# Optimization experiments

Measured on AMD Instinct MI355X. Metric: run time of the kernel, lower is better.

## Reference

```python
"""Hybrid decoder layer with parallel head groups (Hymba-style integration).

One layer = pre-RMSNorm -> ONE combined input projection whose columns are split
between two token mixers that read the same normalised input:
  * Conformer convolution group (512 channels): GLU -> causal depthwise conv (width 31)
    -> LayerNorm over channels -> swish (the final pointwise projection is the conv
    group's row block of the shared output projection)
  * Native-sparse-attention group (8 query heads x 64, 2 KV groups): compressed-block,
    selected-block top-k (gathered) and sliding-window branches, each with its own K/V,
    combined per head by sigmoid gates; ALiBi distance penalties in every branch.
Group outputs are concatenated -> ONE output projection -> residual add;
then pre-RMSNorm squared-ReLU MLP -> residual add; final RMSNorm.

Input  x: (BATCH, SEQ, D_MODEL) float32
Output  : (BATCH, SEQ, D_MODEL)
"""
import jax, jax.numpy as jnp
from jax import lax

D_MODEL = 1024
BATCH = 8
SEQ = 4096
DEPTH = 1

D_CONV = 512
CONV_WIDTH = 31
N_HEADS = 8
HEAD_DIM = 64
N_KV = 2
HPG = N_HEADS // N_KV
D_ATTN = N_HEADS * HEAD_DIM
D_KV = N_KV * HEAD_DIM
N_BRANCH = 3
D_IN = 2 * D_CONV + D_ATTN + 2 * N_BRANCH * D_KV + N_BRANCH * N_HEADS
CMP_BLOCK = 32
CMP_STRIDE = 16
CMP_HIDDEN = 256
SEL_BLOCK = 64
SEL_TOP = 16
WINDOW = 512
Q_CHUNK = 64
D_FF = 4 * D_MODEL
EPS = 1e-6
NEG = -1e30
FORCE = 1e30


def rmsnorm(x, g):
    xf = x.astype(jnp.float32)
    y = xf * lax.rsqrt(jnp.mean(xf * xf, axis=-1, keepdims=True) + EPS)
    return (y * g.astype(jnp.float32)).astype(x.dtype)


def layernorm(x, g, b):
    xf = x.astype(jnp.float32)
    mu = jnp.mean(xf, axis=-1, keepdims=True)
    var = jnp.mean(jnp.square(xf - mu), axis=-1, keepdims=True)
    y = (xf - mu) * lax.rsqrt(var + EPS)
    return (y * g.astype(jnp.float32) + b.astype(jnp.float32)).astype(x.dtype)


def alibi_slopes(n):
    return jnp.exp2(-8.0 * jnp.arange(1, n + 1, dtype=jnp.float32) / n)


def conformer_conv(u_val, u_gate, dw_w, dw_b, ln_g, ln_b):
    u = u_val * jax.nn.sigmoid(u_gate)
    y = lax.conv_general_dilated(
        u, dw_w.astype(u.dtype), window_strides=(1,), padding=[(CONV_WIDTH - 1, 0)],
        dimension_numbers=("NWC", "WIO", "NWC"), feature_group_count=D_CONV) + dw_b
    y = layernorm(y, ln_g, ln_b)
    return jax.nn.silu(y)


def compress(kv, pe, w1, w2):
    B, G, T, dh = kv.shape
    ch = kv.reshape(B, G, T // CMP_STRIDE, CMP_STRIDE, dh)
    blocks = jnp.concatenate([ch[:, :, :-1], ch[:, :, 1:]], axis=3) + pe
    flat = blocks.reshape(B, G, blocks.shape[2], CMP_BLOCK * dh)
    return jax.nn.gelu(flat @ w1) @ w2


def nsa_attention(q, k_cmp, v_cmp, k_sel, v_sel, k_win, v_win, gates,
                  ck_pe, ck_w1, ck_w2, cv_pe, cv_w1, cv_w2):
    B, G, _, T, dh = q.shape
    n_chunks = T // Q_CHUNK
    n_sel = T // SEL_BLOCK
    n_top = min(SEL_TOP, n_sel)
    kc = compress(k_cmp, ck_pe, ck_w1, ck_w2)
    vc = compress(v_cmp, cv_pe, cv_w1, cv_w2)
    n_cmp = kc.shape[2]
    c_idx = jnp.arange(n_cmp)
    cmp_pos = c_idx * CMP_STRIDE + (CMP_BLOCK - 1)
    j_idx = jnp.arange(n_sel)
    overlap = ((c_idx[:, None] * CMP_STRIDE < (j_idx[None, :] + 1) * SEL_BLOCK)
               & (c_idx[:, None] * CMP_STRIDE + CMP_BLOCK > j_idx[None, :] * SEL_BLOCK)
               ).astype(jnp.float32)
    kb = k_sel.reshape(B, G, n_sel, SEL_BLOCK, dh)
    vb = v_sel.reshape(B, G, n_sel, SEL_BLOCK, dh)
    kw = jnp.pad(k_win, ((0, 0), (0, 0), (WINDOW, 0), (0, 0)))
    vw = jnp.pad(v_win, ((0, 0), (0, 0), (WINDOW, 0), (0, 0)))
    slopes = alibi_slopes(N_HEADS).reshape(1, G, HPG, 1, 1)
    scale = HEAD_DIM ** -0.5
    bi = jnp.arange(B)[:, None, None, None]
    gi = jnp.arange(G)[None, :, None, None]

    def chunk(ci):
        q0 = ci * Q_CHUNK
        qc = lax.dynamic_slice_in_dim(q, q0, Q_CHUNK, axis=3) * scale
        gc = lax.dynamic_slice_in_dim(gates, q0, Q_CHUNK, axis=3)
        t = q0 + jnp.arange(Q_CHUNK)

        s = jnp.einsum("bghqd,bgcd->bghqc", qc, kc).astype(jnp.float32)
        dist = (t[:, None] - cmp_pos[None, :]).astype(jnp.float32)
        valid = dist >= 0
        s = jnp.where(valid, s - slopes * dist, NEG)
        p_cmp = jnp.where(valid, jax.nn.softmax(s, axis=-1), 0.0)
        o_cmp = jnp.einsum("bghqc,bgcd->bghqd", p_cmp, vc.astype(jnp.float32))

        imp = jnp.einsum("bghqc,cj->bgqj", p_cmp, overlap)
        jt = t // SEL_BLOCK
        future = j_idx[None, :] > jt[:, None]
        forced = ((j_idx[None, :] == 0) | (j_idx[None, :] == jt[:, None])
                  | (j_idx[None, :] == jt[:, None] - 1))
        imp = jnp.where(forced, FORCE, jnp.where(future, NEG, imp))
        _, idx = lax.top_k(imp, n_top)
        ks = kb[bi, gi, idx]
        vs = vb[bi, gi, idx]
        s_pos = idx[..., None] * SEL_BLOCK + jnp.arange(SEL_BLOCK)
        d = (t[None, None, :, None, None] - s_pos)[:, :, None].astype(jnp.float32)
        s = jnp.einsum("bghqd,bgqnkd->bghqnk", qc, ks).astype(jnp.float32)
        s = jnp.where(d >= 0, s - slopes[..., None] * d, NEG)
        s = s.reshape(B, G, HPG, Q_CHUNK, n_top * SEL_BLOCK)
        p_sel = jax.nn.softmax(s, axis=-1)
        o_sel = jnp.einsum("bghqm,bgqmd->bghqd", p_sel,
                           vs.reshape(B, G, Q_CHUNK, n_top * SEL_BLOCK, dh).astype(jnp.float32))

        kwc = lax.dynamic_slice_in_dim(kw, q0, WINDOW + Q_CHUNK, axis=2)
        vwc = lax.dynamic_slice_in_dim(vw, q0, WINDOW + Q_CHUNK, axis=2)
        w_pos = q0 - WINDOW + jnp.arange(WINDOW + Q_CHUNK)
        dw = (t[:, None] - w_pos[None, :]).astype(jnp.float32)
        valid_w = (dw >= 0) & (dw < WINDOW) & (w_pos >= 0)[None, :]
        s = jnp.einsum("bghqd,bgkd->bghqk", qc, kwc).astype(jnp.float32)
        s = jnp.where(valid_w, s - slopes * dw, NEG)
        p_win = jax.nn.softmax(s, axis=-1)
        o_win = jnp.einsum("bghqk,bgkd->bghqd", p_win, vwc.astype(jnp.float32))

        gf = gc.astype(jnp.float32)
        o = gf[..., 0:1] * o_cmp + gf[..., 1:2] * o_sel + gf[..., 2:3] * o_win
        return o.astype(q.dtype)

    outs = lax.map(chunk, jnp.arange(n_chunks))
    return outs.transpose(1, 0, 4, 2, 3, 5).reshape(B, T, N_HEADS * HEAD_DIM)


def hybrid_layer(x, norm1_g, w_in, dw_w, dw_b, cln_g, cln_b, ck_pe, ck_w1, ck_w2,
                 cv_pe, cv_w1, cv_w2, w_out, norm2_g, w_ff1, w_ff2):
    B, T, _ = x.shape
    h = rmsnorm(x, norm1_g)
    z = h @ w_in
    o1 = D_CONV
    o2 = 2 * D_CONV
    o3 = o2 + D_ATTN
    o4 = o3 + 2 * N_BRANCH * D_KV
    u_val, u_gate, q, kv, g = z[..., :o1], z[..., o1:o2], z[..., o2:o3], z[..., o3:o4], z[..., o4:]
    kv = kv.reshape(B, T, 2 * N_BRANCH, N_KV, HEAD_DIM).transpose(2, 0, 3, 1, 4)
    q = q.reshape(B, T, N_KV, HPG, HEAD_DIM).transpose(0, 2, 3, 1, 4)
    g = jax.nn.sigmoid(g).reshape(B, T, N_KV, HPG, N_BRANCH).transpose(0, 2, 3, 1, 4)
    conv_out = conformer_conv(u_val, u_gate, dw_w, dw_b, cln_g, cln_b)
    attn_out = nsa_attention(q, kv[0], kv[1], kv[2], kv[3], kv[4], kv[5], g,
                             ck_pe, ck_w1, ck_w2, cv_pe, cv_w1, cv_w2)
    x = x + jnp.concatenate([conv_out, attn_out], axis=-1) @ w_out
    h = rmsnorm(x, norm2_g)
    x = x + jnp.square(jax.nn.relu(h @ w_ff1)) @ w_ff2
    return x


def setup_inputs(seed: int = 0) -> dict:
    key = jax.random.key(seed)
    ks = jax.random.split(key, 20)
    L = DEPTH
    nrm = lambda k, shape, s: jax.random.normal(k, shape, jnp.float32) * s
    return {
        "x": jax.random.normal(ks[0], (BATCH, SEQ, D_MODEL), jnp.float32),
        "norm1_g": 1.0 + nrm(ks[1], (L, D_MODEL), 0.01),
        "w_in": nrm(ks[2], (L, D_MODEL, D_IN), D_MODEL ** -0.5),
        "dw_w": nrm(ks[3], (L, CONV_WIDTH, 1, D_CONV), CONV_WIDTH ** -0.5),
        "dw_b": nrm(ks[4], (L, D_CONV), 0.01),
        "cln_g": 1.0 + nrm(ks[5], (L, D_CONV), 0.01),
        "cln_b": nrm(ks[6], (L, D_CONV), 0.01),
        "ck_pe": nrm(ks[7], (L, CMP_BLOCK, HEAD_DIM), 0.1),
        "ck_w1": nrm(ks[8], (L, CMP_BLOCK * HEAD_DIM, CMP_HIDDEN), (CMP_BLOCK * HEAD_DIM) ** -0.5),
        "ck_w2": nrm(ks[9], (L, CMP_HIDDEN, HEAD_DIM), CMP_HIDDEN ** -0.5),
        "cv_pe": nrm(ks[10], (L, CMP_BLOCK, HEAD_DIM), 0.1),
        "cv_w1": nrm(ks[11], (L, CMP_BLOCK * HEAD_DIM, CMP_HIDDEN), (CMP_BLOCK * HEAD_DIM) ** -0.5),
        "cv_w2": nrm(ks[12], (L, CMP_HIDDEN, HEAD_DIM), CMP_HIDDEN ** -0.5),
        "w_out": nrm(ks[13], (L, D_CONV + D_ATTN, D_MODEL), (D_CONV + D_ATTN) ** -0.5),
        "norm2_g": 1.0 + nrm(ks[14], (L, D_MODEL), 0.01),
        "w_ff1": nrm(ks[15], (L, D_MODEL, D_FF), D_MODEL ** -0.5),
        "w_ff2": nrm(ks[16], (L, D_FF, D_MODEL), D_FF ** -0.5),
        "norm_f_g": 1.0 + nrm(ks[17], (D_MODEL,), 0.01),
    }


def reference(x, norm1_g, w_in, dw_w, dw_b, cln_g, cln_b, ck_pe, ck_w1, ck_w2,
              cv_pe, cv_w1, cv_w2, w_out, norm2_g, w_ff1, w_ff2, norm_f_g):
    for l in range(DEPTH):
        x = hybrid_layer(x, norm1_g[l], w_in[l], dw_w[l], dw_b[l], cln_g[l], cln_b[l],
                         ck_pe[l], ck_w1[l], ck_w2[l], cv_pe[l], cv_w1[l], cv_w2[l],
                         w_out[l], norm2_g[l], w_ff1[l], w_ff2[l])
    return rmsnorm(x, norm_f_g)
```

## Files before the change

### kernel.hip

```cpp
#include <hip/hip_runtime.h>
#include <hip/hip_cooperative_groups.h>
#include <cstdio>
namespace cg = cooperative_groups;

#define LAS __attribute__((address_space(3)))
#define DI __device__ __forceinline__
typedef unsigned short bf16_t;
typedef short bf16x8 __attribute__((ext_vector_type(8)));
typedef short s16x4 __attribute__((ext_vector_type(4)));
typedef float f32x4 __attribute__((ext_vector_type(4)));
typedef float f32x2 __attribute__((ext_vector_type(2)));
typedef float f32x16 __attribute__((ext_vector_type(16)));
typedef unsigned u32x4 __attribute__((ext_vector_type(4)));
typedef unsigned u32x2 __attribute__((ext_vector_type(2)));
typedef __bf16 bf16v2 __attribute__((ext_vector_type(2)));

constexpr float LOG2E = 1.4426950408889634f;
constexpr float EPSN = 1e-6f;
constexpr int LDS_BYTES = 147456;
constexpr int MTOK = 32768, TSEQ = 4096, DM = 1024, DFF = 4096;
constexpr float QSCALE = 0.125f * LOG2E;

constexpr size_t MiB = 1024 * 1024;
constexpr size_t XCD_BAR_WORDS_C = 3456;
// ... 474 lines not shown
  __syncthreads();
}

DI void p0_prologue(const Params& p, LAS unsigned char* lds) {
  const int tid = get_tid(), lane = tid & 63, wid = tid >> 6, G = gridDim.x, bx = blockIdx.x;
  unsigned char* ws = p.ws;
  {
    bf16_t* xb = (bf16_t*)(ws + OFF_XB); float* rs1 = (float*)(ws + OFF_RS1);
    for (int r0 = (bx * 8 + wid) * 4; r0 < MTOK; r0 += G * 32) {
      f32x4 a[4][2], c[4][2];
#pragma unroll
      for (int rr = 0; rr < 4; ++rr)
#pragma unroll
        for (int i = 0; i < 2; ++i) { const float* s = p.x + (size_t)(r0 + rr) * 1024 + (lane + 64 * i) * 8; a[rr][i] = __builtin_nontemporal_load((const f32x4*)s); c[rr][i] = __builtin_nontemporal_load((const f32x4*)(s + 4)); }
#pragma unroll
      for (int rr = 0; rr < 4; ++rr) {
        float ss = 0.f;
#pragma unroll
        for (int i = 0; i < 2; ++i) {
          const f32x4 av = a[rr][i], bv = c[rr][i];
          ss += (av[0] * av[0] + av[1] * av[1]) + (av[2] * av[2] + av[3] * av[3]) + (bv[0] * bv[0] + bv[1] * bv[1]) + (bv[2] * bv[2] + bv[3] * bv[3]);
          u32x4 w; w.x = pk2(av[0], av[1]); w.y = pk2(av[2], av[3]); w.z = pk2(bv[0], bv[1]); w.w = pk2(bv[2], bv[3]);
          *(u32x4*)(xb + (size_t)(r0 + rr) * 1024 + (lane + 64 * i) * 8) = w;
        }
        ss = wave_sum(ss);
        if (lane == 0) rs1[r0 + rr] = __builtin_amdgcn_rsqf(ss * (1.0f / 1024.0f) + EPSN);
      }
    }
  }
  { float* z = (float*)(ws + OFF_SSQ2); for (int i = bx * 512 + tid; i < 2 * MTOK; i += G * 512) z[i] = 0.f; }
  for (int pair = bx; pair < 256; pair += G) {
    LAS float* red = (LAS float*)lds;
    const int kv = pair >> 7, n = (pair & 127) * 2 + (tid & 1), ksl = tid >> 1;
    const float* pe = kv ? p.cv_pe : p.ck_pe; const float* w1 = kv ? p.cv_w1 : p.ck_w1;
    float s = 0.f;
#pragma unroll
    for (int k = 0; k < 8; ++k) s += pe[ksl * 8 + k] * w1[(size_t)(ksl * 8 + k) * 256 + n];
    s += __shfl_xor(s, 2); s += __shfl_xor(s, 4); s += __shfl_xor(s, 8); s += __shfl_xor(s, 16); s += __shfl_xor(s, 32);
    if (lane < 2) red[wid * 2 + lane] = s;
    __syncthreads();
    if (tid < 2) { float t = 0.f; for (int i = 0; i < 8; ++i) t += red[i * 2 + tid]; ((float*)(ws + OFF_CB1))[kv * 256 + (pair & 127) * 2 + tid] = t; }
    __syncthreads();
  }
  for (int job = bx; job < 3208; job += 2 * G) {
    const bool has_b = (job + G) < 3208;
    const TJob ta = transpose_job(p, job), tb = transpose_job(p, has_b ? job + G : job);
    transpose_pair(ta, tb, has_b, (LAS float*)lds);
  }
}

constexpr int USTR = 1040;
constexpr int YSTR = 516;
constexpr int C_WOFF = 66560;
DI void conv_load_taps(const Params& p, LAS unsigned char* lds) {
  LAS float* Wp = (LAS float*)(lds + C_WOFF);
  for (int idx = get_tid(); idx < 32 * 256; idx += 512) {
    const int w = idx >> 8, cp = idx & 255;
    f32x2 t = (f32x2){0.f, 0.f};
    if (w < 31) t = *(const f32x2*)(p.dw_w + w * 512 + 2 * cp);
    *(LAS f32x2*)(Wp + ((w >> 2) * 256 + cp) * 8 + (w & 3) * 2) = t;
  }
}
DI void conv_tile(const Params& p, LAS unsigned char* lds, int tile) {
  const int tid = get_tid(), lane = tid & 63, wid = tid >> 6;
  const int b = tile >> 7, t0 = (tile & 127) * 32;
  const bf16_t* uv = (const bf16_t*)(p.ws + OFF_B);
  bf16_t* cat = (bf16_t*)(p.ws + OFF_CAT);
  LAS unsigned char* U = lds; LAS float* Y = (LAS float*)lds;
  const LAS float* Wp = (const LAS float*)(lds + C_WOFF);
  {
    u32x4 vv[8], gv[8];
#pragma unroll
    for (int it = 0; it < 8; ++it) {
      const int idx = tid + 512 * it, row = idx >> 6, ch = idx & 63, t = t0 - 30 + row;
      const int tc = t < 0 ? 0 : (row < 62 ? t : t0);
      const size_t m = (size_t)b * 4096 + tc;
      vv[it] = *(const u32x4*)(uv + m * 1024 + ch * 8); gv[it] = *(const u32x4*)(uv + m * 1024 + 512 + ch * 8);
    }
#pragma unroll
    for (int it = 0; it < 8; ++it) {
      const int idx = tid + 512 * it, row = idx >> 6, ch = idx & 63, t = t0 - 30 + row;
      u32x4 w = (u32x4){0u, 0u, 0u, 0u};
      if (t >= 0 && row < 62) {
#pragma unroll
        for (int j = 0; j < 4; ++j) {
          const float v0 = __uint_as_float(vv[it][j] << 16), v1 = __uint_as_float(vv[it][j] & 0xffff0000u), g0 = __uint_as_float(gv[it][j] << 16), g1 = __uint_as_float(gv[it][j] & 0xffff0000u);
          w[j] = pk2(v0 * sigmoidf_(g0), v1 * sigmoidf_(g1));
        }
      }
      if (row < 63) *(LAS u32x4*)(U + row * USTR + ch * 16) = w;
    }
  }
  __syncthreads();
  const int half = tid >> 8, cp = tid & 255;
  float a0[16], a1[16];
  {
    const f32x2 bias = *(const f32x2*)(p.dw_b + 2 * cp);
#pragma unroll
    for (int o = 0; o < 16; ++o) { a0[o] = bias.x; a1[o] = bias.y; }
#pragma unroll
    for (int og = 0; og < 2; ++og) {
      const LAS unsigned char* ub = U + (half * 16 + og * 8) * USTR + cp * 4;
#pragma unroll 1
      for (int w4 = 0; w4 < 8; ++w4) {
        const f32x4 wa = *(const LAS f32x4*)(Wp + (w4 * 256 + cp) * 8), wb = *(const LAS f32x4*)(Wp + (w4 * 256 + cp) * 8 + 4);
        const float wt0[4] = {wa[0], wa[2], wb[0], wb[2]}, wt1[4] = {wa[1], wa[3], wb[1], wb[3]};
        float u0[11], u1[11];
#pragma unroll
        for (int r = 0; r < 11; ++r) { const unsigned uu = *(const LAS unsigned*)(ub + (w4 * 4 + r) * USTR); u0[r] = __uint_as_float(uu << 16); u1[r] = __uint_as_float(uu & 0xffff0000u); }
#pragma unroll
        for (int o = 0; o < 8; ++o)
#pragma unroll
          for (int k = 0; k < 4; ++k) { a0[og * 8 + o] += u0[o + k] * wt0[k]; a1[og * 8 + o] += u1[o + k] * wt1[k]; }
      }
    }
  }
  __syncthreads();
#pragma unroll
  for (int o = 0; o < 16; ++o) *(LAS f32x2*)(Y + (half * 16 + o) * YSTR + 2 * cp) = (f32x2){a0[o], a1[o]};
  __syncthreads();
  {
    const f32x4 g0 = *(const f32x4*)(p.cln_g + lane * 8), g1 = *(const f32x4*)(p.cln_g + lane * 8 + 4), b0 = *(const f32x4*)(p.cln_b + lane * 8), b1 = *(const f32x4*)(p.cln_b + lane * 8 + 4);
#pragma unroll
    for (int i = 0; i < 4; ++i) {
      const int tok = wid * 4 + i;
      const f32x4 y0 = *(const LAS f32x4*)(Y + tok * YSTR + lane * 8), y1 = *(const LAS f32x4*)(Y + tok * YSTR + lane * 8 + 4);
      float s = (y0[0] + y0[1]) + (y0[2] + y0[3]) + (y1[0] + y1[1]) + (y1[2] + y1[3]);
      s = wave_sum(s);
      const float mu = s * (1.0f / 512.0f);
      const f32x4 d0 = y0 - mu, d1 = y1 - mu;
      float q = (d0[0] * d0[0] + d0[1] * d0[1]) + (d0[2] * d0[2] + d0[3] * d0[3]) + (d1[0] * d1[0] + d1[1] * d1[1]) + (d1[2] * d1[2] + d1[3] * d1[3]);
      q = wave_sum(q);
      const float rstd = __builtin_amdgcn_rsqf(q * (1.0f / 512.0f) + EPSN);
      f32x4 o0 = d0 * rstd * g0 + b0, o1 = d1 * rstd * g1 + b1;
#pragma unroll
      for (int j = 0; j < 4; ++j) { o0[j] = o0[j] * sigmoidf_(o0[j]); o1[j] = o1[j] * sigmoidf_(o1[j]); }
      u32x4 w; w.x = pk2(o0[0], o0[1]); w.y = pk2(o0[2], o0[3]); w.z = pk2(o1[0], o1[1]); w.w = pk2(o1[2], o1[3]);
      *(u32x4*)(cat + ((size_t)b * 4096 + t0 + tok) * 1024 + lane * 8) = w;
    }
  }
  __syncthreads();
}

constexpr int KVSTR = 144;
constexpr int VSTR = 144;
constexpr int A_GRP = 4 * 64 * KVSTR;
constexpr int A_KOFF = 0, A_VOFF = 2 * 64 * KVSTR;
constexpr int A_SLAB = 2 * A_GRP;
constexpr int SLAB_FLOATS = 32 * 65;
constexpr int A_SEL = A_SLAB + 8 * SLAB_FLOATS * 4;
constexpr int A_OR = A_SEL + 512;
constexpr int A_CNT = A_OR + 16;
constexpr int A_NXT = A_CNT + 32;
static_assert(A_NXT + 32 <= LDS_BYTES - 16, "attention LDS map");

DI void group_sync(LAS unsigned* cnt, unsigned& tgt, int lane) {
  tgt += 4u;
  __builtin_amdgcn_fence(__ATOMIC_RELEASE, "workgroup");
  if (lane == 0) __hip_atomic_fetch_add(cnt, 1u, __ATOMIC_RELAXED, __HIP_MEMORY_SCOPE_WORKGROUP);
  while ((int)(__hip_atomic_load(cnt, __ATOMIC_RELAXED, __HIP_MEMORY_SCOPE_WORKGROUP) - tgt) < 0) __builtin_amdgcn_s_sleep(0);
  __builtin_amdgcn_fence(__ATOMIC_ACQUIRE, "workgroup");
}

constexpr float ATT_THR = 8.0f;
template <int KIND, bool MASKED>
DI void attn_scores(LAS unsigned char* kbuf, int jc, const bf16x8 (&qf)[4], float slope2, float sc, int tq, int jt, unsigned long long mymask, float mref, f32x16 (&S)[2], int q, int h) {
  float base2; int kmin = -1, kmax = 64;
  if (KIND <= 1) {
    const int lim = 64 * jt + tq - 31 - 1024 * jc - 64 * h;
    base2 = -slope2 * (float)lim - mref; kmax = lim >> 4;
  } else {
    base2 = slope2 * (float)(64 * (jc - jt) + 4 * h - tq) - mref;
    if (MASKED && jc == jt) kmax = tq - 4 * h;
    if (MASKED && KIND == 3 && jc == jt - 8) kmin = tq - 4 * h;
    if (KIND == 2) base2 = ((mymask >> jc) & 1ull) ? base2 : -1e30f;
  }
  bf16x8 kf[2][4];
#pragma unroll
  for (int kb = 0; kb < 2; ++kb)
#pragma unroll
    for (int ks = 0; ks < 4; ++ks) kf[kb][ks] = *(const LAS bf16x8*)(kbuf + (32 * kb + q) * KVSTR + 32 * ks + 16 * h);
  __builtin_amdgcn_sched_barrier(0);
#pragma unroll
  for (int kb = 0; kb < 2; ++kb)
#pragma unroll
    for (int i = 0; i < 16; ++i) S[kb][i] = __builtin_fmaf(sc, (float)(32 * kb + 8 * (i >> 2) + (i & 3)), base2);
#pragma unroll
  for (int ks = 0; ks < 4; ++ks)
#pragma unroll
    for (int kb = 0; kb < 2; ++kb) S[kb] = __builtin_amdgcn_mfma_f32_32x32x16_bf16(kf[kb][ks], qf[ks], S[kb], 0, 0, 0);
  if (MASKED) {
    const unsigned range = (unsigned)(kmax - kmin);
#pragma unroll
    for (int kb = 0; kb < 2; ++kb)
#pragma unroll
      for (int i = 0; i < 16; ++i) {
        const int keyc = 32 * kb + 8 * (i >> 2) + (i & 3);
        const bool ok = (kmax > kmin) && ((unsigned)(keyc - kmin - 1) < range);
        S[kb][i] = ok ? S[kb][i] : -INFINITY;
      }
  }
}
DI float attn_exp_sum(f32x16 (&S)[2]) {
  float pa = 0.f, pb = 0.f;
#pragma unroll
  for (int i = 0; i < 16; ++i) {
    const float p0 = __builtin_amdgcn_exp2f(S[0][i]), p1 = __builtin_amdgcn_exp2f(S[1][i]);
    S[0][i] = p0; S[1][i] = p1; pa += p0; asm volatile("" : "+v"(pa)); pb += p1; asm volatile("" : "+v"(pb));
  }
  return pa + pb;
}
constexpr float ATT_SUM_CAP = 16777216.0f;
template <int KIND, bool MASKED>
DI void attn_tile(LAS unsigned char* kbuf, LAS unsigned char* vbuf, int jc, const bf16x8 (&qf)[4], float slope2, float sc, int tq, int jt, unsigned long long mymask,
                  float& m_run, float& l_run, float l2inv, f32x16 (&O)[2], LAS float* slab, int q, int h, int q4, int p4, int g1) {
  f32x16 S[2];
  attn_scores<KIND, MASKED>(kbuf, jc, qf, slope2, sc, tq, jt, mymask, (KIND == 1) ? (m_run - l2inv) : m_run, S, q, h);
  s16x4 vlo[2][2][2], vhi[2][2][2];
  if (KIND != 0) {
#pragma unroll
    for (int kb = 0; kb < 2; ++kb)
#pragma unroll
      for (int s = 0; s < 2; ++s)
#pragma unroll
        for (int db = 0; db < 2; ++db) {
          LAS unsigned char* va = vbuf + (32 * kb + 16 * s + 4 * h + q4) * VSTR + (32 * db + 16 * g1) * 2 + 8 * p4;
          vlo[kb][s][db] = __builtin_amdgcn_ds_read_tr16_b64_v4i16((LAS s16x4*)va);
          vhi[kb][s][db] = __builtin_amdgcn_ds_read_tr16_b64_v4i16((LAS s16x4*)(va + 8 * VSTR));
        }
    __builtin_amdgcn_sched_barrier(0);
  }
  if (KIND != 1) {
    float ps = attn_exp_sum(S);
    if (__any(!(ps < ATT_SUM_CAP))) {
      asm volatile("s_nop 0" ::: "memory");
      attn_scores<KIND, MASKED>(kbuf, jc, qf, slope2, sc, tq, jt, mymask, m_run, S, q, h);
      float mx = fmaxf(S[0][0], S[1][0]);
#pragma unroll
      for (int i = 1; i < 16; ++i) mx = fmaxf(fmaxf(mx, S[0][i]), S[1][i]);
      mx = fmaxf(mx, __shfl_xor(mx, 32));
      const float d = fmaxf(mx, 0.f), alpha = __builtin_amdgcn_exp2f(-d);
      m_run += d; l_run *= alpha;
#pragma unroll
      for (int kb = 0; kb < 2; ++kb)
#pragma unroll
        for (int i = 0; i < 16; ++i) S[kb][i] -= d;
      if (KIND != 0) {
#pragma unroll
        for (int db = 0; db < 2; ++db)
#pragma unroll
          for (int i = 0; i < 16; ++i) O[db][i] *= alpha;
      }
      ps = attn_exp_sum(S);
    }
    l_run += ps;
  } else {
#pragma unroll
    for (int kb = 0; kb < 2; ++kb)
#pragma unroll
      for (int i = 0; i < 16; ++i) S[kb][i] = __builtin_amdgcn_exp2f(S[kb][i]);
#pragma unroll
    for (int kb = 0; kb < 2; ++kb)
#pragma unroll
      for (int gi = 0; gi < 4; ++gi) {
        const int jm = 16 * jc + 8 * kb + 2 * gi + h;
        float s4 = S[kb][4 * gi] + S[kb][4 * gi + 1]; asm volatile("" : "+v"(s4)); s4 += S[kb][4 * gi + 2]; asm volatile("" : "+v"(s4)); s4 += S[kb][4 * gi + 3];
        __hip_atomic_fetch_add(slab + q * 65 + jm, s4, __ATOMIC_RELAXED, __HIP_MEMORY_SCOPE_WORKGROUP);
        __hip_atomic_fetch_add(slab + q * 65 + jm + 1, S[kb][4 * gi + 3], __ATOMIC_RELAXED, __HIP_MEMORY_SCOPE_WORKGROUP);
      }
  }
  if (KIND != 0) {
#pragma unroll
    for (int kb = 0; kb < 2; ++kb)
#pragma unroll
      for (int s = 0; s < 2; ++s) {
        u32x4 pw;
        pw.x = pk2(S[kb][8 * s + 0], S[kb][8 * s + 1]); pw.y = pk2(S[kb][8 * s + 2], S[kb][8 * s + 3]);
        pw.z = pk2(S[kb][8 * s + 4], S[kb][8 * s + 5]); pw.w = pk2(S[kb][8 * s + 6], S[kb][8 * s + 7]);
        const bf16x8 pf = __builtin_bit_cast(bf16x8, pw);
#pragma unroll
        for (int db = 0; db < 2; ++db) {
          const bf16x8 vf = __builtin_shufflevector(vlo[kb][s][db], vhi[kb][s][db], 0, 1, 2, 3, 4, 5, 6, 7);
          O[db] = __builtin_amdgcn_mfma_f32_32x32x16_bf16(vf, pf, O[db], 0, 0, 0);
        }
      }
  }
}

template <int KIND>
DI void attn_branch(LAS unsigned char* gl, LAS unsigned* cnt, unsigned& tgt, const bf16_t* Kg, const bf16_t* Vg, unsigned long long tmask, const bf16x8 (&qf)[4], float slope2, int tq, int jt,
                    unsigned long long mymask, float& m_run, float& l_run, float invl, f32x16 (&O)[2], LAS float* slab) {
  const int gt = get_tid() & 255, lane = gt & 63, q = lane & 31, h = lane >> 5;
  const int i16 = lane & 15, q4 = i16 >> 2, p4 = i16 & 3, g1 = (lane >> 4) & 1;
  const float sc = (KIND <= 1) ? slope2 * 16.0f : slope2;
  const int woff = (gt >> 3) * KVSTR + (gt & 7) * 16;
  int j = __builtin_ctzll(tmask); tmask &= tmask - 1;
  const u32x4 z4 = (u32x4){0u, 0u, 0u, 0u};
  u32x4 ka = *(const u32x4*)(Kg + (size_t)j * 4096 + gt * 8), kb = *(const u32x4*)(Kg + (size_t)j * 4096 + 2048 + gt * 8), va = z4, vb = z4;
  if (KIND != 0) { va = *(const u32x4*)(Vg + (size_t)j * 4096 + gt * 8); vb = *(const u32x4*)(Vg + (size_t)j * 4096 + 2048 + gt * 8); }
  int buf = 0;
  for (;;) {
    LAS unsigned char* kbuf = gl + A_KOFF + buf * (64 * KVSTR); LAS unsigned char* vbuf = gl + A_VOFF + buf * (64 * VSTR);
    *(LAS u32x4*)(kbuf + woff) = ka; *(LAS u32x4*)(kbuf + 32 * KVSTR + woff) = kb;
    if (KIND != 0) { *(LAS u32x4*)(vbuf + woff) = va; *(LAS u32x4*)(vbuf + 32 * VSTR + woff) = vb; }
    group_sync(cnt, tgt, lane);
    const int jc = j;
    const bool more = (tmask != 0ull);
    if (more) {
      j = __builtin_ctzll(tmask); tmask &= tmask - 1;
      ka = *(const u32x4*)(Kg + (size_t)j * 4096 + gt * 8); kb = *(const u32x4*)(Kg + (size_t)j * 4096 + 2048 + gt * 8);
      if (KIND != 0) { va = *(const u32x4*)(Vg + (size_t)j * 4096 + gt * 8); vb = *(const u32x4*)(Vg + (size_t)j * 4096 + 2048 + gt * 8); }
    }
    if (KIND <= 1 || jc == jt || (KIND == 3 && jc == jt - 8)) attn_tile<KIND, true>(kbuf, vbuf, jc, qf, slope2, sc, tq, jt, mymask, m_run, l_run, invl, O, slab, q, h, q4, p4, g1);
    else attn_tile<KIND, (KIND <= 1)>(kbuf, vbuf, jc, qf, slope2, sc, tq, jt, mymask, m_run, l_run, invl, O, slab, q, h, q4, p4, g1);
    buf ^= 1;
    if (!more) break;
  }
  group_sync(cnt, tgt, lane);
}

DI int queue_pop(unsigned* qbase, unsigned xcc) {
  for (unsigned qq = 0; qq < 8u; ++qq) {
    const unsigned x2 = (xcc + qq) & 7u;
    const unsigned i = __hip_atomic_fetch_add(qbase + 64 * x2, 1u, __ATOMIC_RELAXED, __HIP_MEMORY_SCOPE_AGENT);
    if (i < 256u) return (int)(x2 * 256u + i);
  }
  return -1;
}
DI void attn_item(const Params& p, LAS unsigned char* lds, int grp, unsigned& tgt, int enc, int& nenc, unsigned xcc) {
  const int gt = get_tid() & 255, lane = gt & 63, hh = __builtin_amdgcn_readfirstlane(gt >> 6), q = lane & 31, h = lane >> 5;
  const int bg = 2 * (enc >> 8) + ((enc >> 7) & 1), jt32 = 127 - (enc & 127);
  int popv = -1;
  if (gt == 0) popv = queue_pop((unsigned*)(p.ws + OFF_QCNT), xcc);
  const int b = bg >> 1, g = bg & 1, head = g * 4 + hh, jt = jt32 >> 1, tq = (jt32 & 1) * 32 + q, t = jt * 64 + tq;
  const size_t mrow = (size_t)b * 4096 + t;
  const bf16_t* Qp = (const bf16_t*)(p.ws + OFF_Q);
  const bf16_t* KV = (const bf16_t*)(p.ws + OFF_KV);
  const float* gates = (const float*)(p.ws + OFF_GATES);
  bf16_t* cat = (bf16_t*)(p.ws + OFF_CAT);
  float* osc = (float*)(p.ws + OFF_B) + mrow * 512 + head * 64 + 4 * h;
  LAS unsigned char* gl = lds + grp * A_GRP;
  LAS float* slab = (LAS float*)(lds + A_SLAB) + (grp * 4 + hh) * SLAB_FLOATS;
  LAS unsigned long long* selm = (LAS unsigned long long*)(lds + A_SEL) + grp * 32;
  LAS unsigned long long* orm = (LAS unsigned long long*)(lds + A_OR) + grp;
  LAS unsigned* cnt = (LAS unsigned*)(lds + A_CNT + 16 * grp);
  for (int i = lane; i < SLAB_FLOATS; i += 64) slab[i] = 0.f;
  if (gt == 0) *orm = 0ull;
  bf16x8 qf[4];
#pragma unroll
  for (int ks = 0; ks < 4; ++ks) qf[ks] = *(const bf16x8*)(Qp + mrow * 512 + head * 64 + 16 * ks + 8 * h);
  const float slope2 = __builtin_amdgcn_exp2f(-(float)(head + 1)) * LOG2E;
  const float g_cmp = gates[mrow * 24 + head * 3 + 0], g_sel = gates[mrow * 24 + head * 3 + 1], g_win = gates[mrow * 24 + head * 3 + 2];
  const size_t bgoff = (size_t)bg * 4096 * 64;
  const bf16_t* Ksel = KV + (size_t)2 * 16 * 4096 * 64 + bgoff; const bf16_t* Vsel = KV + (size_t)3 * 16 * 4096 * 64 + bgoff;
  const bf16_t* Kwin = KV + (size_t)4 * 16 * 4096 * 64 + bgoff; const bf16_t* Vwin = KV + (size_t)5 * 16 * 4096 * 64 + bgoff;
  const bf16_t* Kc = (const bf16_t*)(p.ws + OFF_KC) + (size_t)bg * 256 * 64; const bf16_t* Vc = (const bf16_t*)(p.ws + OFF_VC) + (size_t)bg * 256 * 64;
  f32x16 O[2];
#pragma unroll
  for (int db = 0; db < 2; ++db)
#pragma unroll
    for (int i = 0; i < 16; ++i) O[db][i] = 0.f;
  {
    const int ncmp = 4 * jt + 2 * (jt32 & 1) + 1, ntile = (ncmp + 63) >> 6;
    const unsigned long long cm = (1ull << ntile) - 1ull;
    float m_run = 0.f, l_run = 0.f;
    attn_branch<0>(gl, cnt, tgt, Kc, Vc, cm, qf, slope2, tq, jt, 0ull, m_run, l_run, 0.f, O, slab);
    const float lt = l_run + __shfl_xor(l_run, 32);
    const float invl = (lt > 0.f) ? __builtin_amdgcn_logf(1.0f / lt) : -INFINITY;
    attn_branch<1>(gl, cnt, tgt, Kc, Vc, cm, qf, slope2, tq, jt, 0ull, m_run, l_run, invl, O, slab);
#pragma unroll
    for (int db = 0; db < 2; ++db)
#pragma unroll
      for (int gi = 0; gi < 4; ++gi) {
        *(f32x4*)(osc + 32 * db + 8 * gi) = (f32x4){O[db][4 * gi], O[db][4 * gi + 1], O[db][4 * gi + 2], O[db][4 * gi + 3]} * g_cmp;
        O[db][4 * gi] = 0.f; O[db][4 * gi + 1] = 0.f; O[db][4 * gi + 2] = 0.f; O[db][4 * gi + 3] = 0.f;
      }
  }
  {
    const LAS float* slabs = (const LAS float*)(lds + A_SLAB) + grp * 4 * SLAB_FLOATS;
    unsigned long long worm = 0ull;
    for (int tt = 0; tt < 8; ++tt) {
      const int tok = hh * 8 + tt;
      float v = 0.f;
#pragma unroll
      for (int h2 = 0; h2 < 4; ++h2) v += slabs[h2 * SLAB_FLOATS + tok * 65 + lane];
      if (lane == 0 || lane == jt || lane == jt - 1) v = 1e30f; else if (lane > jt) v = -1e30f;
      unsigned key = __float_as_uint(v); key = (key & 0x80000000u) ? ~key : (key | 0x80000000u);
      unsigned prefix = 0u;
#pragma unroll
      for (int bit = 31; bit >= 0; --bit) {
        const unsigned cand = prefix | (1u << bit);
        const unsigned long long mge = __ballot(key >= cand);
        prefix = (__popcll(mge) >= 16) ? cand : prefix;
      }
      const unsigned long long mgt = __ballot(key > prefix), meq = __ballot(key == prefix);
      const int need = 16 - __popcll(mgt);
      const int rank_eq = __popcll(meq & ((1ull << lane) - 1ull));
      const unsigned long long msk = mgt | __ballot((key == prefix) && (rank_eq < need));
      if (lane == 0) selm[tok] = msk;
      worm |= msk;
    }
    if (lane == 0) atomicOr((unsigned long long*)orm, worm);
  }
  if (gt == 0) *(LAS int*)(lds + A_NXT + 16 * grp) = popv;
  group_sync(cnt, tgt, lane);
  nenc = *(const LAS int*)(lds + A_NXT + 16 * grp);
  const unsigned long long mymask = selm[q];
  const unsigned long long ormask = *orm;
  const unsigned long long causal = (jt >= 63) ? ~0ull : ((2ull << jt) - 1ull);
  const int jlo = jt >= 8 ? jt - 8 : 0;
  {
    float m_run = 0.f, l_run = 0.f;
    attn_branch<2>(gl, cnt, tgt, Ksel, Vsel, ormask & causal, qf, slope2, tq, jt, mymask, m_run, l_run, 0.f, O, slab);
    const float lt = l_run + __shfl_xor(l_run, 32);
    const float sc = lt > 0.f ? g_sel / lt : 0.f;
#pragma unroll
    for (int db = 0; db < 2; ++db)
#pragma unroll
      for (int gi = 0; gi < 4; ++gi) {
        const f32x4 pv = *(const f32x4*)(osc + 32 * db + 8 * gi);
        *(f32x4*)(osc + 32 * db + 8 * gi) = pv + (f32x4){O[db][4 * gi], O[db][4 * gi + 1], O[db][4 * gi + 2], O[db][4 * gi + 3]} * sc;
        O[db][4 * gi] = 0.f; O[db][4 * gi + 1] = 0.f; O[db][4 * gi + 2] = 0.f; O[db][4 * gi + 3] = 0.f;
      }
  }
  {
    const unsigned long long wm = causal & ~((1ull << jlo) - 1ull);
    float m_run = 0.f, l_run = 0.f;
    attn_branch<3>(gl, cnt, tgt, Kwin, Vwin, wm, qf, slope2, tq, jt, 0ull, m_run, l_run, 0.f, O, slab);
    const float lt = l_run + __shfl_xor(l_run, 32);
    const float sc = lt > 0.f ? g_win / lt : 0.f;
#pragma unroll
    for (int db = 0; db < 2; ++db)
#pragma unroll
      for (int gi = 0; gi < 4; ++gi) {
        const f32x4 v = *(const f32x4*)(osc + 32 * db + 8 * gi) + (f32x4){O[db][4 * gi], O[db][4 * gi + 1], O[db][4 * gi + 2], O[db][4 * gi + 3]} * sc;
        u32x2 w; w.x = pk2(v[0], v[1]); w.y = pk2(v[2], v[3]);
        *(u32x2*)(cat + mrow * 1024 + 512 + head * 64 + 32 * db + 8 * gi + 4 * h) = w;
      }
  }
}

__global__ void __launch_bounds__(512, 2) fwd_megakernel(Params p) {
  extern __shared__ __attribute__((aligned(16))) unsigned char smem[];
  LAS unsigned char* lds = (LAS unsigned char*)smem;
  cg::grid_group grid = cg::this_grid();
  const int G = gridDim.x, bx = blockIdx.x;
  unsigned char* ws = p.ws;
  if (p.ws == nullptr) grid.sync();
  volatile LAS unsigned* bst = (volatile LAS unsigned*)(lds + LDS_BYTES - 16);
  if (threadIdx.x == 0) { bst[0] = 0u; bst[1] = 0u; }
  __syncthreads();
  const XcdBarrier gbar = xcd_barrier_post((unsigned*)(ws + OFF_BAR), bst);

  p0_prologue(p, lds);
  xcd_barrier(gbar);

  {
    pg8::Gemm g{(const bf16_t*)(ws + OFF_XB), (const bf16_t*)(ws + OFF_WIN), 1024, 1024, 1024, (size_t)256 * 1024 * 2, (size_t)256 * 1024 * 2};
    pg8::StaticOrder S; S.init(MTOK, 2560, G, bx);
    Epi1 E{(const float*)(ws + OFF_RS1), (bf16_t*)(ws + OFF_B), (bf16_t*)(ws + OFF_Q), (bf16_t*)(ws + OFF_KV), (float*)(ws + OFF_GATES)};
    pg8::gemm_phase<Epi1, pg8::StaticOrder, true, true>(lds, g, S, E);
  }
  xcd_barrier(gbar);

  {
    const int ncmp = (G > 64) ? 32 : 0;
    if (bx < ncmp) {
      const int kv = bx >> 4, pm = bx & 15;
      pg8::Gemm g{(const bf16_t*)(ws + OFF_KV) + (size_t)kv * 16 * 4096 * 64, (const bf16_t*)(ws + OFF_CW1) + (size_t)kv * 256 * 2048, 1024, 2048, 2048, (size_t)4096 * 64 * 2, 0};
      pg8::SingleUnit S{pm, 0};
      EpiCmp E{(const float*)(ws + OFF_CB1) + kv * 256, (const bf16_t*)(ws + OFF_CW2) + kv * 64 * 256, (bf16_t*)(ws + (kv ? OFF_VC : OFF_KC))};
      pg8::gemm_phase<EpiCmp, pg8::SingleUnit, false, true>(lds, g, S, E);
    } else {
      conv_load_taps(p, lds);
      for (int tile = bx - ncmp; tile < 1024; tile += G - ncmp) conv_tile(p, lds, tile);
    }
    if (ncmp == 0) {
      for (int un = bx; un < 32; un += G) {
        const int kv = un >> 4, pm = un & 15;
        pg8::Gemm g{(const bf16_t*)(ws + OFF_KV) + (size_t)kv * 16 * 4096 * 64, (const bf16_t*)(ws + OFF_CW1) + (size_t)kv * 256 * 2048, 1024, 2048, 2048, (size_t)4096 * 64 * 2, 0};
        pg8::SingleUnit S{pm, 0};
        EpiCmp E{(const float*)(ws + OFF_CB1) + kv * 256, (const bf16_t*)(ws + OFF_CW2) + kv * 64 * 256, (bf16_t*)(ws + (kv ? OFF_VC : OFF_KC))};
        pg8::gemm_phase<EpiCmp, pg8::SingleUnit, false, true>(lds, g, S, E);
      }
    }
  }
  xcd_barrier(gbar);

  {
    const int tid3 = get_tid(), grp = __builtin_amdgcn_readfirstlane(tid3 >> 8);
    if (tid3 < 2) *(LAS unsigned*)(lds + A_CNT + 16 * tid3) = 0u;
    __syncthreads();
    unsigned tgt = 0u;
    const int gt3 = tid3 & 255, lane3 = tid3 & 63;
    const unsigned xcc = xb_xcc_id();
    LAS unsigned* cnt3 = (LAS unsigned*)(lds + A_CNT + 16 * grp);
    if (gt3 == 0) *(LAS int*)(lds + A_NXT + 16 * grp) = queue_pop((unsigned*)(ws + OFF_QCNT), xcc);
    group_sync(cnt3, tgt, lane3);
    int enc = *(const LAS int*)(lds + A_NXT + 16 * grp);
    group_sync(cnt3, tgt, lane3);
    while (enc >= 0) { int nenc = -1; attn_item(p, lds, grp, tgt, enc, nenc, xcc); enc = nenc; }
  }
  xcd_barrier(gbar);

  {
    pg8::Gemm g{(const bf16_t*)(ws + OFF_CAT), (const bf16_t*)(ws + OFF_WOUT), 1024, 1024, 1024, (size_t)256 * 1024 * 2, (size_t)256 * 1024 * 2};
    pg8::StaticOrder S; S.init(MTOK, 1024, G, bx);
    EpiRes<false, true> E{(const bf16_t*)(ws + OFF_XB), p.out, (bf16_t*)(ws + OFF_B), (float*)(ws + OFF_SSQ2)};
    pg8::gemm_phase<EpiRes<false, true>, pg8::StaticOrder, true, true>(lds, g, S, E);
  }
  xcd_barrier(gbar);

  {
    pg8::Gemm g{(const bf16_t*)(ws + OFF_B), (const bf16_t*)(ws + OFF_WFF1), 1024, 1024, 1024, (size_t)256 * 1024 * 2, (size_t)256 * 1024 * 2};
    pg8::StaticOrder S; S.init(MTOK, 4096, G, bx);
    EpiFF1 E{(const float*)(ws + OFF_SSQ2), (bf16_t*)(ws + OFF_H)};
    pg8::gemm_phase<EpiFF1, pg8::StaticOrder, true, true>(lds, g, S, E);
  }
  xcd_barrier(gbar);

  const int fuse_final = (G == 256) ? 1 : 0;
  {
    pg8::Gemm g{(const bf16_t*)(ws + OFF_H), (const bf16_t*)(ws + OFF_WFF2), 4096, 4096, 4096, (size_t)256 * 4096 * 2, (size_t)256 * 4096 * 2};
    pg8::StaticOrder S; S.init(MTOK, 1024, G, bx);
    EpiFinal E{(const bf16_t*)(ws + OFF_B), p.out, (float*)(ws + OFF_SSQ3), (unsigned*)(ws + OFF_PCNT), p.norm_f_g, fuse_final};
    pg8::gemm_phase<EpiFinal, pg8::StaticOrder, true, true>(lds, g, S, E);
  }
  if (!fuse_final) {
    xcd_barrier(gbar);
    const int tid = get_tid(), lane = tid & 63, wid = tid >> 6;
    const float* ssq = (const float*)(ws + OFF_SSQ3);
    f32x4 gn[4];
#pragma unroll
    for (int i = 0; i < 4; ++i) gn[i] = *(const f32x4*)(p.norm_f_g + (lane + 64 * i) * 4);
    for (int r = bx * 8 + wid; r < MTOK; r += G * 8) {
      const float s = __builtin_amdgcn_rsqf(ssq[r] * (1.0f / 1024.0f) + EPSN);
      float* row = p.out + (size_t)r * 1024;
#pragma unroll
// ... 30 lines not shown
```

Baseline: 1.248 ms.

## Fuse compressed-branch two-pass attention into one pass with deferred slab normalisation

The compressed-attention branch used to run twice: a first pass to get the softmax normaliser, then a second pass that both accumulated O and wrote normalised probabilities into the selection slab. It now runs once, accumulating unnormalised O and slab scores together, rescaling the slab when the running max changes, and applying 1/l afterwards via an LDS-shared per-row inverse and an extra group sync. V fragment loads are moved inline next to the PV MFMAs, K loads are interleaved with the score MFMAs, and the work-item encoding that maps enc to batch-group and tile is changed. The aim is to halve the compressed-branch QK and exp work, at the cost of an added sync, slab rescaling and a different scheduling/ordering of work items.

```diff
diff --git a/kernel.hip b/kernel.hip
--- a/kernel.hip
+++ b/kernel.hip
@@ -650,7 +650,8 @@
 constexpr int A_OR = A_SEL + 512;
 constexpr int A_CNT = A_OR + 16;
 constexpr int A_NXT = A_CNT + 32;
-static_assert(A_NXT + 32 <= LDS_BYTES - 16, "attention LDS map");
+constexpr int A_LINV = A_NXT + 32;
+static_assert(A_LINV + 1024 <= LDS_BYTES - 16, "attention LDS map");
 
 DI void group_sync(LAS unsigned* cnt, unsigned& tgt, int lane) {
   tgt += 4u;
@@ -673,20 +674,16 @@
     if (MASKED && KIND == 3 && jc == jt - 8) kmin = tq - 4 * h;
     if (KIND == 2) base2 = ((mymask >> jc) & 1ull) ? base2 : -1e30f;
   }
-  bf16x8 kf[2][4];
-#pragma unroll
-  for (int kb = 0; kb < 2; ++kb)
-#pragma unroll
-    for (int ks = 0; ks < 4; ++ks) kf[kb][ks] = *(const LAS bf16x8*)(kbuf + (32 * kb + q) * KVSTR + 32 * ks + 16 * h);
-  __builtin_amdgcn_sched_barrier(0);
-#pragma unroll
-  for (int kb = 0; kb < 2; ++kb)
+#pragma unroll
+  for (int kb = 0; kb < 2; ++kb) {
 #pragma unroll
     for (int i = 0; i < 16; ++i) S[kb][i] = __builtin_fmaf(sc, (float)(32 * kb + 8 * (i >> 2) + (i & 3)), base2);
 #pragma unroll
-  for (int ks = 0; ks < 4; ++ks)
-#pragma unroll
-    for (int kb = 0; kb < 2; ++kb) S[kb] = __builtin_amdgcn_mfma_f32_32x32x16_bf16(kf[kb][ks], qf[ks], S[kb], 0, 0, 0);
+    for (int ks = 0; ks < 4; ++ks) {
+      const bf16x8 kf = *(const LAS bf16x8*)(kbuf + (32 * kb + q) * KVSTR + 32 * ks + 16 * h);
+      S[kb] = __builtin_amdgcn_mfma_f32_32x32x16_bf16(kf, qf[ks], S[kb], 0, 0, 0);
+    }
+  }
   if (MASKED) {
     const unsigned range = (unsigned)(kmax - kmin);
 #pragma unroll
@@ -700,35 +697,20 @@
   }
 }
 DI float attn_exp_sum(f32x16 (&S)[2]) {
-  float pa = 0.f, pb = 0.f;
-#pragma unroll
-  for (int i = 0; i < 16; ++i) {
-    const float p0 = __builtin_amdgcn_exp2f(S[0][i]), p1 = __builtin_amdgcn_exp2f(S[1][i]);
-    S[0][i] = p0; S[1][i] = p1; pa += p0; asm volatile("" : "+v"(pa)); pb += p1; asm volatile("" : "+v"(pb));
-  }
-  return pa + pb;
+  float ps = 0.f;
+#pragma unroll
+  for (int kb = 0; kb < 2; ++kb)
+#pragma unroll
+    for (int i = 0; i < 16; ++i) { const float pv = __builtin_amdgcn_exp2f(S[kb][i]); S[kb][i] = pv; ps += pv; asm volatile("" : "+v"(ps)); }
+  return ps;
 }
 constexpr float ATT_SUM_CAP = 16777216.0f;
 template <int KIND, bool MASKED>
 DI void attn_tile(LAS unsigned char* kbuf, LAS unsigned char* vbuf, int jc, const bf16x8 (&qf)[4], float slope2, float sc, int tq, int jt, unsigned long long mymask,
                   float& m_run, float& l_run, float l2inv, f32x16 (&O)[2], LAS float* slab, int q, int h, int q4, int p4, int g1) {
   f32x16 S[2];
-  attn_scores<KIND, MASKED>(kbuf, jc, qf, slope2, sc, tq, jt, mymask, (KIND == 1) ? (m_run - l2inv) : m_run, S, q, h);
-  s16x4 vlo[2][2][2], vhi[2][2][2];
-  if (KIND != 0) {
-#pragma unroll
-    for (int kb = 0; kb < 2; ++kb)
-#pragma unroll
-      for (int s = 0; s < 2; ++s)
-#pragma unroll
-        for (int db = 0; db < 2; ++db) {
-          LAS unsigned char* va = vbuf + (32 * kb + 16 * s + 4 * h + q4) * VSTR + (32 * db + 16 * g1) * 2 + 8 * p4;
-          vlo[kb][s][db] = __builtin_amdgcn_ds_read_tr16_b64_v4i16((LAS s16x4*)va);
-          vhi[kb][s][db] = __builtin_amdgcn_ds_read_tr16_b64_v4i16((LAS s16x4*)(va + 8 * VSTR));
-        }
-    __builtin_amdgcn_sched_barrier(0);
-  }
-  if (KIND != 1) {
+  attn_scores<KIND, MASKED>(kbuf, jc, qf, slope2, sc, tq, jt, mymask, m_run, S, q, h);
+  {
     float ps = attn_exp_sum(S);
     if (__any(!(ps < ATT_SUM_CAP))) {
       asm volatile("s_nop 0" ::: "memory");
@@ -749,14 +731,12 @@
 #pragma unroll
           for (int i = 0; i < 16; ++i) O[db][i] *= alpha;
       }
+      if (KIND == 1) { for (int jj = h; jj < 65; jj += 2) slab[q * 65 + jj] *= alpha; }
       ps = attn_exp_sum(S);
     }
     l_run += ps;
-  } else {
-#pragma unroll
-    for (int kb = 0; kb < 2; ++kb)
-#pragma unroll
-      for (int i = 0; i < 16; ++i) S[kb][i] = __builtin_amdgcn_exp2f(S[kb][i]);
+  }
+  if (KIND == 1) {
 #pragma unroll
     for (int kb = 0; kb < 2; ++kb)
 #pragma unroll
@@ -778,7 +758,10 @@
         const bf16x8 pf = __builtin_bit_cast(bf16x8, pw);
 #pragma unroll
         for (int db = 0; db < 2; ++db) {
-          const bf16x8 vf = __builtin_shufflevector(vlo[kb][s][db], vhi[kb][s][db], 0, 1, 2, 3, 4, 5, 6, 7);
+          LAS unsigned char* va = vbuf + (32 * kb + 16 * s + 4 * h + q4) * VSTR + (32 * db + 16 * g1) * 2 + 8 * p4;
+          const s16x4 lo = __builtin_amdgcn_ds_read_tr16_b64_v4i16((LAS s16x4*)va);
+          const s16x4 hi = __builtin_amdgcn_ds_read_tr16_b64_v4i16((LAS s16x4*)(va + 8 * VSTR));
+          const bf16x8 vf = __builtin_shufflevector(lo, hi, 0, 1, 2, 3, 4, 5, 6, 7);
           O[db] = __builtin_amdgcn_mfma_f32_32x32x16_bf16(vf, pf, O[db], 0, 0, 0);
         }
       }
@@ -827,7 +810,7 @@
 }
 DI void attn_item(const Params& p, LAS unsigned char* lds, int grp, unsigned& tgt, int enc, int& nenc, unsigned xcc) {
   const int gt = get_tid() & 255, lane = gt & 63, hh = __builtin_amdgcn_readfirstlane(gt >> 6), q = lane & 31, h = lane >> 5;
-  const int bg = 2 * (enc >> 8) + ((enc >> 7) & 1), jt32 = 127 - (enc & 127);
+  const int bg = 2 * (enc >> 8) + (enc & 1), jt32 = 127 - ((enc & 255) >> 1);
   int popv = -1;
   if (gt == 0) popv = queue_pop((unsigned*)(p.ws + OFF_QCNT), xcc);
   const int b = bg >> 1, g = bg & 1, head = g * 4 + hh, jt = jt32 >> 1, tq = (jt32 & 1) * 32 + q, t = jt * 64 + tq;
@@ -862,18 +845,20 @@
     const int ncmp = 4 * jt + 2 * (jt32 & 1) + 1, ntile = (ncmp + 63) >> 6;
     const unsigned long long cm = (1ull << ntile) - 1ull;
     float m_run = 0.f, l_run = 0.f;
-    attn_branch<0>(gl, cnt, tgt, Kc, Vc, cm, qf, slope2, tq, jt, 0ull, m_run, l_run, 0.f, O, slab);
+    attn_branch<1>(gl, cnt, tgt, Kc, Vc, cm, qf, slope2, tq, jt, 0ull, m_run, l_run, 0.f, O, slab);
     const float lt = l_run + __shfl_xor(l_run, 32);
-    const float invl = (lt > 0.f) ? __builtin_amdgcn_logf(1.0f / lt) : -INFINITY;
-    attn_branch<1>(gl, cnt, tgt, Kc, Vc, cm, qf, slope2, tq, jt, 0ull, m_run, l_run, invl, O, slab);
+    const float invl = lt > 0.f ? __builtin_amdgcn_rcpf(lt) : 0.f;
+    if (h == 0) ((LAS float*)(lds + A_LINV))[(grp * 4 + hh) * 32 + q] = invl;
+    const float gsc = g_cmp * invl;
 #pragma unroll
     for (int db = 0; db < 2; ++db)
 #pragma unroll
       for (int gi = 0; gi < 4; ++gi) {
-        *(f32x4*)(osc + 32 * db + 8 * gi) = (f32x4){O[db][4 * gi], O[db][4 * gi + 1], O[db][4 * gi + 2], O[db][4 * gi + 3]} * g_cmp;
+        *(f32x4*)(osc + 32 * db + 8 * gi) = (f32x4){O[db][4 * gi], O[db][4 * gi + 1], O[db][4 * gi + 2], O[db][4 * gi + 3]} * gsc;
         O[db][4 * gi] = 0.f; O[db][4 * gi + 1] = 0.f; O[db][4 * gi + 2] = 0.f; O[db][4 * gi + 3] = 0.f;
       }
   }
+  group_sync(cnt, tgt, lane);
   {
     const LAS float* slabs = (const LAS float*)(lds + A_SLAB) + grp * 4 * SLAB_FLOATS;
     unsigned long long worm = 0ull;
@@ -881,7 +866,7 @@
       const int tok = hh * 8 + tt;
       float v = 0.f;
 #pragma unroll
-      for (int h2 = 0; h2 < 4; ++h2) v += slabs[h2 * SLAB_FLOATS + tok * 65 + lane];
+      for (int h2 = 0; h2 < 4; ++h2) v += slabs[h2 * SLAB_FLOATS + tok * 65 + lane] * ((const LAS float*)(lds + A_LINV))[(grp * 4 + h2) * 32 + tok];
       if (lane == 0 || lane == jt || lane == jt - 1) v = 1e30f; else if (lane > jt) v = -1e30f;
       unsigned key = __float_as_uint(v); key = (key & 0x80000000u) ? ~key : (key | 0x80000000u);
       unsigned prefix = 0u;
```

Measured after the change: 1.234 ms. About the same (-1.1%).
